# Kernel optimization log

Hardware: AMD Instinct MI355X
Metric: run time of the kernel (lower is better)

## Reference

```python
import math
import jax, jax.numpy as jnp
from jax import lax
import numpy as np

D_MODEL = 2048
BATCH = 4
SEQ = 2048
DEPTH = 1
DEC_BATCH = 128
DEC_SEQ = 4
PAST_LEN = 16384

N_HEADS_A = 8
HEAD_DK = 128
HEAD_DV = 128
QK_WIDTH = N_HEADS_A * HEAD_DK
V_WIDTH = N_HEADS_A * HEAD_DV
CONV_W = 4
CONV_CH = 2 * QK_WIDTH + V_WIDTH
CHUNK = 64
POOL_WINDOWS = (2, 4, 8, 16)
N_POOL_GROUPS = 4
POOL_WIDTH = D_MODEL // 2
POOL_GROUP = POOL_WIDTH // N_POOL_GROUPS
POOL_MAX = 16
D_FF = ((8 * D_MODEL + 3 * 256 - 1) // (3 * 256)) * 256
IN_SIZES = (QK_WIDTH, QK_WIDTH, V_WIDTH, V_WIDTH, N_HEADS_A, N_HEADS_A, POOL_WIDTH, D_MODEL, D_MODEL)
IN_WIDTH = 2 * QK_WIDTH + 2 * V_WIDTH + 2 * N_HEADS_A + POOL_WIDTH + 2 * D_MODEL
EPS = 1e-6


def rms_norm(x, gain):
    xf = x.astype(jnp.float32)
    y = xf * lax.rsqrt(jnp.mean(xf * xf, axis=-1, keepdims=True) + EPS)
    return (y * gain.astype(jnp.float32)).astype(x.dtype)


def l2_norm(x):
    xf = x.astype(jnp.float32)
    return xf * lax.rsqrt(jnp.sum(xf * xf, axis=-1, keepdims=True) + EPS)


def ada_modulate(h, shift, scale):
    return h * (1.0 + scale[:, None, :]) + shift[:, None, :]


def causal_conv_silu(x, buf, w):
    T = x.shape[1]
    xp = jnp.concatenate([buf.astype(x.dtype), x], axis=1)
    y = xp[:, 0:T] * w[0]
    for j in range(1, CONV_W):
        y = y + xp[:, j:j + T] * w[j]
    return jax.nn.silu(y), xp[:, -(CONV_W - 1):]


def gated_delta_chunked(q, k, v, g, beta, s0):
    B, T, H, DK = q.shape
    DV = v.shape[-1]
    C = CHUNK if T % CHUNK == 0 else T
    N = T // C

    def blk(t):
        t = t.reshape((B, N, C) + t.shape[2:])
        return jnp.moveaxis(t, 3, 2) if t.ndim == 5 else jnp.moveaxis(t, 3, 2)

    q = blk(q) * (DK ** -0.5)
    k = blk(k)
    v = blk(v)
    g = blk(g)
    beta = blk(beta)
    decay = jnp.cumsum(g, axis=-1)
    idx = jnp.arange(C)
    causal = idx[:, None] >= idx[None, :]
    strict = idx[:, None] > idx[None, :]
    diff = decay[..., :, None] - decay[..., None, :]
    lmask = jnp.where(causal, jnp.exp(jnp.where(causal, diff, 0.0)), 0.0)
    kb = k * beta[..., None]
    m = jnp.where(strict, jnp.einsum('bnhrd,bnhsd->bnhrs', kb, k) * lmask, 0.0)
    eye = jnp.eye(C, dtype=jnp.float32)
    tmat = lax.linalg.triangular_solve(eye + m, jnp.broadcast_to(eye, m.shape), left_side=True, lower=True, unit_diagonal=True)
    u_base = jnp.einsum('bnhrs,bnhsv->bnhrv', tmat, v * beta[..., None])
    w_dec = jnp.einsum('bnhrs,bnhsd->bnhrd', tmat, kb * jnp.exp(decay)[..., None])
    qk = jnp.einsum('bnhrd,bnhsd->bnhrs', q, k) * lmask
    last = decay[..., -1:]
    k_tail = k * jnp.exp(last - decay)[..., None]
    q_dec = q * jnp.exp(decay)[..., None]
    chunk_decay = jnp.exp(last[..., 0])
    xs = (u_base.swapaxes(0, 1), w_dec.swapaxes(0, 1), qk.swapaxes(0, 1), k_tail.swapaxes(0, 1), q_dec.swapaxes(0, 1), chunk_decay.swapaxes(0, 1))

    def step(s, inp):
        u_b, w_d, qk_c, k_t, q_d, cd = inp
        u = u_b - jnp.einsum('bhrd,bhdv->bhrv', w_d, s)
        o = jnp.einsum('bhrd,bhdv->bhrv', q_d, s) + jnp.einsum('bhrs,bhsv->bhrv', qk_c, u)
        s = s * cd[..., None, None] + jnp.einsum('bhrd,bhrv->bhdv', k_t, u)
        return s, o

    s_fin, o = lax.scan(step, s0, xs)
    o = jnp.transpose(o, (1, 0, 3, 2, 4)).reshape(B, T, H, DV)
    return o, s_fin


def multiscale_pool(x, buf, pos0):
    B, T, W = x.shape
    P = POOL_MAX - 1
    xp = jnp.concatenate([buf.astype(x.dtype), x], axis=1)
    cs = jnp.cumsum(xp.astype(jnp.float32), axis=1)
    cs = jnp.concatenate([jnp.zeros((B, 1, W), jnp.float32), cs], axis=1)
    pos = pos0 + jnp.arange(T)
    xf = x.astype(jnp.float32)
    outs = []
    for gi in range(N_POOL_GROUPS):
        w = POOL_WINDOWS[gi]
        lo, hi = gi * POOL_GROUP, (gi + 1) * POOL_GROUP
        s = cs[:, P + 1:P + 1 + T, lo:hi] - cs[:, P + 1 - w:P + 1 - w + T, lo:hi]
        cnt = jnp.minimum(w, pos + 1).astype(jnp.float32)
        outs.append(s / cnt[None, :, None] - xf[:, :, lo:hi])
    return jnp.concatenate(outs, axis=-1).astype(x.dtype), xp[:, -P:]


def token_mixers(u, conv_buf, s0, pool_buf, pos0, w_in, conv_w, a_log, dt_bias, o_norm_g, pool_w, pool_scale, w_proj_a, w_proj_b, w_out):
    B, T, _ = u.shape
    f32 = jnp.float32
    proj = u @ w_in
    splits = np.cumsum(IN_SIZES)[:-1].tolist()
    q, k, v, z, a, b, xpool, ga, gb = jnp.split(proj, splits, axis=-1)
    qkv, conv_new = causal_conv_silu(jnp.concatenate([q, k, v], axis=-1), conv_buf, conv_w)
    q, k, v = jnp.split(qkv, [QK_WIDTH, 2 * QK_WIDTH], axis=-1)
    q = l2_norm(q.reshape(B, T, N_HEADS_A, HEAD_DK))
    k = l2_norm(k.reshape(B, T, N_HEADS_A, HEAD_DK))
    v = v.reshape(B, T, N_HEADS_A, HEAD_DV).astype(f32)
    beta = jax.nn.sigmoid(b.astype(f32))
    g = -jnp.exp(a_log.astype(f32)) * jax.nn.softplus(a.astype(f32) + dt_bias.astype(f32))
    o, s_new = gated_delta_chunked(q, k, v, g, beta, s0.astype(f32))
    o = rms_norm(o, o_norm_g) * jax.nn.silu(z.reshape(B, T, N_HEADS_A, HEAD_DV).astype(f32))
    y_a = o.reshape(B, T, V_WIDTH).astype(u.dtype) @ w_proj_a
    y_p, pool_new = multiscale_pool(xpool, pool_buf, pos0)
    y_p = jnp.einsum('btgc,gcd->btgd', y_p.reshape(B, T, N_POOL_GROUPS, POOL_GROUP), pool_w).reshape(B, T, POOL_WIDTH) * pool_scale
    y_b = y_p @ w_proj_b
    merged = jax.nn.sigmoid(ga) * y_a + jax.nn.sigmoid(gb) * y_b
    return merged @ w_out, s_new.astype(s0.dtype), conv_new, pool_new


def decoder_layer(x, c, s0, conv_buf, pool_buf, pos0, w_ada, b_ada, norm1_g, w_in, conv_w, a_log, dt_bias, o_norm_g, pool_w, pool_scale, w_proj_a, w_proj_b, w_out, norm2_g, w_gate_up, w_down):
    mod = jax.nn.silu(c) @ w_ada + b_ada
    sh1, sc1, gt1, sh2, sc2, gt2 = jnp.split(mod, 6, axis=-1)
    u = ada_modulate(rms_norm(x, norm1_g), sh1, sc1)
    mix, s_new, conv_new, pool_new = token_mixers(u, conv_buf, s0, pool_buf, pos0, w_in, conv_w, a_log, dt_bias, o_norm_g, pool_w, pool_scale, w_proj_a, w_proj_b, w_out)
    x = x + gt1[:, None, :] * mix
    h = ada_modulate(rms_norm(x, norm2_g), sh2, sc2)
    gate, up = jnp.split(h @ w_gate_up, 2, axis=-1)
    x = x + gt2[:, None, :] * ((jax.nn.silu(gate) * up) @ w_down)
    return x, s_new, conv_new, pool_new


def setup_inputs(seed: int = 0) -> dict:
    key = jax.random.key(seed)
    ks = jax.random.split(key, 26)
    f32 = jnp.float32
    L = DEPTH

    def nrm(k, shape, s):
        return jax.random.normal(k, shape, f32) * s

    dt = jnp.exp(jax.random.uniform(ks[13], (L, N_HEADS_A), f32, math.log(1e-3), math.log(1e-1)))
    dt_bias = dt + jnp.log(-jnp.expm1(-dt))
    return {
        'x_prompt': nrm(ks[0], (BATCH, SEQ, D_MODEL), 1.0),
        'x_sample': nrm(ks[1], (DEC_BATCH, DEC_SEQ, D_MODEL), 1.0),
        'c_prompt': nrm(ks[2], (BATCH, D_MODEL), 1.0),
        'c_sample': nrm(ks[3], (DEC_BATCH, D_MODEL), 1.0),
        'state_delta': nrm(ks[4], (L, DEC_BATCH, N_HEADS_A, HEAD_DK, HEAD_DV), 0.1),
        'state_conv': nrm(ks[5], (L, DEC_BATCH, CONV_W - 1, CONV_CH), 1.0),
        'state_pool': nrm(ks[6], (L, DEC_BATCH, POOL_MAX - 1, POOL_WIDTH), 1.0),
        'w_ada': nrm(ks[7], (L, D_MODEL, 6 * D_MODEL), 0.5 * D_MODEL ** -0.5),
        'b_ada': nrm(ks[8], (L, 6 * D_MODEL), 0.01),
        'norm1_g': 1.0 + nrm(ks[9], (L, D_MODEL), 0.02),
        'w_in': nrm(ks[10], (L, D_MODEL, IN_WIDTH), D_MODEL ** -0.5),
        'conv_w': nrm(ks[11], (L, CONV_W, CONV_CH), CONV_W ** -0.5),
        'a_log': jnp.log(jax.random.uniform(ks[12], (L, N_HEADS_A), f32, 1.0, 16.0)),
        'dt_bias': dt_bias,
        'o_norm_g': 1.0 + nrm(ks[14], (L, HEAD_DV), 0.02),
        'pool_w': nrm(ks[15], (L, N_POOL_GROUPS, POOL_GROUP, POOL_GROUP), POOL_GROUP ** -0.5),
        'pool_scale': 1.0 + nrm(ks[16], (L, POOL_WIDTH), 0.1),
        'w_proj_a': nrm(ks[17], (L, V_WIDTH, D_MODEL), V_WIDTH ** -0.5),
        'w_proj_b': nrm(ks[18], (L, POOL_WIDTH, D_MODEL), POOL_WIDTH ** -0.5),
        'w_out': nrm(ks[19], (L, D_MODEL, D_MODEL), D_MODEL ** -0.5),
        'norm2_g': 1.0 + nrm(ks[20], (L, D_MODEL), 0.02),
        'w_gate_up': nrm(ks[21], (L, D_MODEL, 2 * D_FF), D_MODEL ** -0.5),
        'w_down': nrm(ks[22], (L, D_FF, D_MODEL), D_FF ** -0.5),
        'final_g': 1.0 + nrm(ks[23], (D_MODEL,), 0.02),
    }


def reference(x_prompt, x_sample, c_prompt, c_sample, state_delta, state_conv, state_pool, w_ada, b_ada, norm1_g, w_in, conv_w, a_log, dt_bias, o_norm_g, pool_w, pool_scale, w_proj_a, w_proj_b, w_out, norm2_g, w_gate_up, w_down, final_g):
    xp, xs = x_prompt, x_sample
    dp, cp, pp, ds, cs, ps = [], [], [], [], [], []
    for l in range(DEPTH):
        lw = (w_ada[l], b_ada[l], norm1_g[l], w_in[l], conv_w[l], a_log[l], dt_bias[l], o_norm_g[l], pool_w[l], pool_scale[l], w_proj_a[l], w_proj_b[l], w_out[l], norm2_g[l], w_gate_up[l], w_down[l])
        s0_p = jnp.zeros((BATCH, N_HEADS_A, HEAD_DK, HEAD_DV), state_delta.dtype)
        conv0_p = jnp.zeros((BATCH, CONV_W - 1, CONV_CH), xp.dtype)
        pool0_p = jnp.zeros((BATCH, POOL_MAX - 1, POOL_WIDTH), xp.dtype)
        xp, s_p, c_p, p_p = decoder_layer(xp, c_prompt, s0_p, conv0_p, pool0_p, 0, *lw)
        xs, s_s, c_s, p_s = decoder_layer(xs, c_sample, state_delta[l], state_conv[l], state_pool[l], PAST_LEN, *lw)
        dp.append(s_p); cp.append(c_p); pp.append(p_p)
        ds.append(s_s); cs.append(c_s); ps.append(p_s)
    y_prompt = rms_norm(xp, final_g)
    y_sample = rms_norm(xs, final_g)
    return (y_prompt, y_sample, jnp.stack(dp), jnp.stack(cp), jnp.stack(pp), jnp.stack(ds), jnp.stack(cs), jnp.stack(ps))
```

## Files before the change

kernel.hip:

```cpp
#include <hip/hip_runtime.h>
#include <hip/hip_cooperative_groups.h>
#include <cstdio>
#include <cstring>
namespace cg = cooperative_groups;

#ifndef MK_PER_PHASE
#define MK_PER_PHASE 0
#endif

#define LAS __attribute__((address_space(3)))
typedef unsigned short bf16_t;
typedef short bf16x8 __attribute__((ext_vector_type(8)));
typedef float f32x4 __attribute__((ext_vector_type(4)));
typedef float f32x2 __attribute__((ext_vector_type(2)));
typedef unsigned u32x4 __attribute__((ext_vector_type(4)));
typedef unsigned u32x2 __attribute__((ext_vector_type(2)));

constexpr int DM = 2048, TP = 8192, TS = 512, TT = 8704, NB = 132;
constexpr int NPROJ = 9472;
constexpr int DFF = 5632;
constexpr int MODW = 12288;
constexpr float EPS = 1e-6f;
constexpr int C_Q = 0, C_K = 1024, C_V = 2048, C_Z = 3072, C_XP = 4096, C_GA = 5120, C_GB = 7168, C_AB = 9216;
constexpr size_t O_Y = 0, O_DP = 17825792, O_CP = 18350080, O_PP = 18386944, O_DS = 18448384, O_CS = 35225600, O_PS = 36405248;
// ... 7 lines not shown
constexpr size_t WS_AADA = WS_PW + (size_t)1024 * 256 * 2;
constexpr size_t WS_MOD = WS_AADA + (size_t)256 * 2048 * 2;
constexpr size_t WS_G = WS_MOD + (size_t)NB * MODW * 4;
constexpr size_t WS_BETA = WS_G + (size_t)TT * 8 * 4;
constexpr size_t WS_CD = WS_BETA + (size_t)TT * 8 * 4;
constexpr size_t WS_U = WS_CD + 4096;
constexpr size_t WS_QN = WS_U + (size_t)TT * 2048 * 2;
constexpr size_t WS_KN = WS_QN + (size_t)TT * 1024 * 2;
constexpr size_t WS_VV = WS_KN + (size_t)TT * 1024 * 2;
constexpr size_t WS_YP = WS_VV + (size_t)TT * 1024 * 2;
constexpr size_t WS_WDC = WS_YP + (size_t)TT * 1024 * 2;
constexpr size_t WS_QD = WS_WDC + (size_t)1024 * 64 * 128 * 2;
constexpr size_t WS_KT = WS_QD + (size_t)1024 * 64 * 128 * 2;
constexpr size_t WS_QK = WS_KT + (size_t)1024 * 64 * 128 * 2;
constexpr size_t WS_PROJ = WS_QK + (size_t)1024 * 64 * 64 * 2;
constexpr size_t WS_END = WS_PROJ + (size_t)TT * NPROJ * 2;
constexpr size_t WS_PB10 = WS_PROJ;
constexpr size_t WS_PB13 = WS_PROJ + (size_t)TT * DFF * 2;
static_assert(WS_PB13 + (size_t)11 * TS * DM * 4 <= WS_END && (WS_PB13 % 256) == 0, "partials");
static_assert(WS_END + 16384 <= 501510720ull, "workspace too large");
static_assert((WS_PROJ % 256) == 0 && (WS_QK % 256) == 0 && (WS_U % 256) == 0, "align");

constexpr int LDS_BYTES = 147456;

struct Params {
    const float* in[24];
    float* out;
    unsigned char* ws;
    int ph_lo, ph_hi;
};

__device__ __forceinline__ float bf2f(unsigned short x) { return __uint_as_float(((unsigned)x) << 16); }
__device__ __forceinline__ unsigned short f2bf(float f) { unsigned u = __float_as_uint(f); u += 0x7FFFu + ((u >> 16) & 1u); return (unsigned short)(u >> 16); }
__device__ __forceinline__ unsigned pk2(float lo, float hi) { return (unsigned)f2bf(lo) | ((unsigned)f2bf(hi) << 16); }
__device__ __forceinline__ void unpack8(const u32x4 w, float* f) {
    f[0] = __uint_as_float(w.x << 16); f[1] = __uint_as_float(w.x & 0xffff0000u);
    f[2] = __uint_as_float(w.y << 16); f[3] = __uint_as_float(w.y & 0xffff0000u);
    f[4] = __uint_as_float(w.z << 16); f[5] = __uint_as_float(w.z & 0xffff0000u);
    f[6] = __uint_as_float(w.w << 16); f[7] = __uint_as_float(w.w & 0xffff0000u);
}
__device__ __forceinline__ u32x4 pack8(const float* f) { u32x4 w; w.x = pk2(f[0], f[1]); w.y = pk2(f[2], f[3]); w.z = pk2(f[4], f[5]); w.w = pk2(f[6], f[7]); return w; }
__device__ __forceinline__ float sigmoidf_(float x) { return 1.0f / (1.0f + __expf(-x)); }
__device__ __forceinline__ float siluf_(float x) { return x / (1.0f + __expf(-x)); }
__device__ __forceinline__ int bidx_of_row(int row) { return row < TP ? (row >> 11) : 4 + ((row - TP) >> 2); }

namespace pg8 {
constexpr int BM = 256, BK = 64, HALF = 128, HTB = HALF * BK * 2, STAGE_BYTES = 8 * HTB, NXCD = 8, WGM = 8;
__host__ __device__ __forceinline__ int lds_byte(int r, int c) { const int st = (r >> 4) * 2 + (c >> 5), rr = r & 15, cc = c & 31, ob = rr * 64 + cc * 2; return st * 1024 + (ob ^ (((ob >> 9) & 1) << 5)); }
__host__ __device__ __forceinline__ void stage_rc(int b, int& R, int& C) { const int st = b / 1024, sb = b % 1024, swz = sb ^ (((sb >> 9) & 1) << 5); R = (st >> 1) * 16 + swz / 64; C = (st & 1) * 32 + (swz % 64) / 2; }
__host__ __device__ __forceinline__ int perm32(int rho) { const int n = rho >> 4, i = rho & 15; return 8 * (i >> 2) + 4 * n + (i & 3); }

struct Unit { int pm, pn, kt0, nkt, piece; };
struct Gemm { const bf16_t* A; const bf16_t* Bt; int lda, ldb, K; size_t a_pn_off; };

__device__ __forceinline__ void tile_of(int wgid, int nM, int nN, Unit& u) {
    const int nwg = nM * nN;
    { const int q = nwg / NXCD, r = nwg % NXCD, xcd = wgid % NXCD, off = wgid / NXCD; wgid = (xcd < r ? xcd * (q + 1) : r * (q + 1) + (xcd - r) * q) + off; }
    const int nig = WGM * nN, gid = wgid / nig, fm = gid * WGM, gsz = (nM - fm) < WGM ? (nM - fm) : WGM;
    u.pm = fm + ((wgid % nig) % gsz); u.pn = (wgid % nig) / gsz;
}
struct StaticOrder {
    int nM, nN, nwg, G, c, ntk;
    __device__ __forceinline__ void init(int M, int N, int K, int G_, int c_) { nM = M / BM; nN = N / BM; nwg = nM * nN; G = G_; c = c_; ntk = K / BK; }
    __device__ __forceinline__ bool next(int i, Unit& u) const {
        const long L = (long)i * G + c; if (L >= nwg) return false;
        tile_of((int)L, nM, nN, u); u.kt0 = 0; u.nkt = ntk; u.piece = -1; return true;
    }
};
struct OneUnitOrder {
    int n, c, ntk;
    __device__ __forceinline__ bool next(int i, Unit& u) const { if (i != 0 || c >= n) return false; u.pm = 0; u.pn = c; u.kt0 = 0; u.nkt = ntk; u.piece = -1; return true; }
};
struct SplitOrder {
    int G, c, ntk, pk, npc;
    __device__ __forceinline__ bool next(int i, Unit& u) const {
        const int L = i * G + c;
        const bool full = L < 256;
        int fpm, fpn;
        { int wgid = full ? L : 0; const int xcd = wgid % NXCD, off = wgid / NXCD; wgid = xcd * 32 + off;
          const int nig = WGM * 8, gid = wgid / nig, fm = gid * WGM; fpm = fm + ((wgid % nig) % WGM); fpn = (wgid % nig) / WGM; }
        const int pidx = full ? 0 : L - 256, tile = pidx / npc, pc = pidx - tile * npc;
        u.pm = full ? fpm : 32 + (tile >> 3); u.pn = full ? fpn : (tile & 7); u.kt0 = full ? 0 : pc * pk; u.nkt = full ? ntk : pk; u.piece = full ? -1 : pc;
        return full || pidx < 16 * npc;
    }
};

template <class Epi, class Sched>
__device__ __forceinline__ void gemm_phase(LAS unsigned char* lds, const Gemm g, const Sched& S, const Epi& E) {
    const int tid = threadIdx.x, wid = __builtin_amdgcn_readfirstlane(tid >> 6), lane = tid & 63, wr = wid >> 2, wc = wid & 3, fr = lane & 15, fq = lane >> 4;
    unsigned voffA[2], voffB[2];
#pragma unroll
    for (int i = 0; i < 2; ++i) { int R, C; stage_rc(tid * 16 + i * 8192, R, C); const int Rb = Epi::PERM ? ((R & ~31) + perm32(R & 31)) : R;
        voffA[i] = (unsigned)(R * g.lda + C) * 2u; voffB[i] = (unsigned)(Rb * g.ldb + C) * 2u; }
    const size_t kstep = (size_t)(BK * 2);
    const size_t hstepA = (size_t)HALF * g.lda * 2, hstepB = (size_t)HALF * g.ldb * 2;
    const size_t tstepA = 2 * hstepA, tstepB = 2 * hstepB;
    const unsigned ldsw = (unsigned)wid * 1024u;
    const int aoff = lds_byte(wr * 64 + fr, fq * 8), boff = lds_byte(wc * 32 + fr, fq * 8);
#define PG8_SA(b, h) (((b) * 2 + (h)) * HTB)
#define PG8_SB(b, h) ((4 + (b) * 2 + (h)) * HTB)
#define PG8_STAGE(bufoff, gbase, voff) do { _Pragma("unroll") for (int _i = 0; _i < 2; ++_i) \
        __builtin_amdgcn_global_load_lds((const unsigned*)((const char*)(gbase) + (voff)[_i]), (LAS unsigned*)(lds + (bufoff) + ldsw + _i * 8192), 16, 0, 0); } while (0)
#define PG8_LDA(dst, b, h) do { _Pragma("unroll") for (int m = 0; m < 4; ++m) _Pragma("unroll") for (int k = 0; k < 2; ++k) dst[m][k] = *(const LAS bf16x8*)(lds + PG8_SA(b, h) + aoff + m * 2048 + k * 1024); } while (0)
#define PG8_LDB(dst, b, h) do { _Pragma("unroll") for (int n = 0; n < 2; ++n) _Pragma("unroll") for (int k = 0; k < 2; ++k) dst[n][k] = *(const LAS bf16x8*)(lds + PG8_SB(b, h) + boff + n * 2048 + k * 1024); } while (0)
#define PG8_MMA(ai, bj, At, Bt) do { __builtin_amdgcn_s_setprio(1); _Pragma("unroll") for (int m = 0; m < 4; ++m) _Pragma("unroll") for (int n = 0; n < 2; ++n) _Pragma("unroll") for (int k = 0; k < 2; ++k) \
        acc[ai][bj][m][n] = __builtin_amdgcn_mfma_f32_16x16x32_bf16(Bt[n][k], At[m][k], acc[ai][bj][m][n], 0, 0, 0); __builtin_amdgcn_s_setprio(0); } while (0)
#define PG8_WAIT_V(n) asm volatile("s_waitcnt vmcnt(" #n ")" ::: "memory")
#define PG8_WAIT_L(n) asm volatile("s_waitcnt lgkmcnt(" #n ")" ::: "memory")
#define PG8_BAR __builtin_amdgcn_s_barrier()
#define PG8_SCHED __builtin_amdgcn_sched_barrier(0)
    Unit cur, nxt; int ui = 0;
    if (!S.next(0, cur)) return;
    f32x4 acc[2][2][4][2];
#pragma unroll
    for (int a = 0; a < 2; ++a)
#pragma unroll
        for (int b = 0; b < 2; ++b)
#pragma unroll
            for (int m = 0; m < 4; ++m)
#pragma unroll
                for (int n = 0; n < 2; ++n) acc[a][b][m][n] = (f32x4){0.f, 0.f, 0.f, 0.f};
    bf16x8 At[4][2], B0[2][2], B1[2][2];
    const char* cA = (const char*)g.A + (size_t)cur.pm * tstepA + (size_t)cur.pn * g.a_pn_off + (size_t)cur.kt0 * kstep; const char* cB = (const char*)g.Bt + (size_t)cur.pn * tstepB + (size_t)cur.kt0 * kstep;
    PG8_STAGE(PG8_SB(0, 0), cB, voffB); PG8_STAGE(PG8_SA(0, 0), cA, voffA); PG8_STAGE(PG8_SB(0, 1), cB + hstepB, voffB); PG8_STAGE(PG8_SA(0, 1), cA + hstepA, voffA);
    if (wr == 1) PG8_BAR;
    PG8_WAIT_V(4); PG8_BAR;
    PG8_STAGE(PG8_SB(1, 0), cB + kstep, voffB); PG8_STAGE(PG8_SA(1, 0), cA + kstep, voffA); PG8_STAGE(PG8_SB(1, 1), cB + hstepB + kstep, voffB);
    PG8_WAIT_V(6); PG8_BAR;
    for (;;) {
        const bool has_next = S.next(ui + 1, nxt);
        const char* nA = has_next ? (const char*)g.A + (size_t)nxt.pm * tstepA + (size_t)nxt.pn * g.a_pn_off + (size_t)nxt.kt0 * kstep : cA; const char* nB = has_next ? (const char*)g.Bt + (size_t)nxt.pn * tstepB + (size_t)nxt.kt0 * kstep : cB;
        const int nt = cur.nkt;
#pragma unroll 1
        for (int t = 0; t < nt; t += 2) {
            const bool last = (t == nt - 2);
            const char* a1 = cA + (size_t)(t + 1) * kstep;
            const char* a2 = last ? nA : cA + (size_t)(t + 2) * kstep; const char* b2 = last ? nB : cB + (size_t)(t + 2) * kstep;
            const char* a3 = a2 + kstep; const char* b3 = b2 + kstep;
            PG8_LDB(B0, 0, 0); PG8_SCHED; PG8_LDA(At, 0, 0); PG8_STAGE(PG8_SA(1, 1), a1 + hstepA, voffA);
            PG8_WAIT_L(8); PG8_BAR; PG8_WAIT_L(0); PG8_MMA(0, 0, At, B0); PG8_BAR; PG8_SCHED;
            PG8_LDB(B1, 0, 1); PG8_STAGE(PG8_SB(0, 0), b2, voffB);
            PG8_BAR; PG8_WAIT_L(0); PG8_MMA(0, 1, At, B1); PG8_BAR;
            PG8_LDA(At, 0, 1); PG8_STAGE(PG8_SA(0, 0), a2, voffA);
            PG8_BAR; PG8_WAIT_L(0); PG8_MMA(1, 0, At, B0); PG8_BAR; PG8_SCHED;
            PG8_STAGE(PG8_SB(0, 1), b2 + hstepB, voffB);
            PG8_WAIT_V(6); PG8_BAR; PG8_MMA(1, 1, At, B1); PG8_BAR;
            PG8_LDB(B0, 1, 0); PG8_SCHED; PG8_LDA(At, 1, 0); PG8_STAGE(PG8_SA(0, 1), a2 + hstepA, voffA);
            PG8_WAIT_L(8); PG8_BAR; PG8_WAIT_L(0); PG8_MMA(0, 0, At, B0); PG8_BAR; PG8_SCHED;
            PG8_LDB(B1, 1, 1); PG8_STAGE(PG8_SB(1, 0), b3, voffB);
            PG8_BAR; PG8_WAIT_L(0); PG8_MMA(0, 1, At, B1); PG8_BAR;
            PG8_LDA(At, 1, 1); PG8_STAGE(PG8_SA(1, 0), a3, voffA);
            PG8_BAR; PG8_WAIT_L(0); PG8_MMA(1, 0, At, B0); PG8_BAR; PG8_SCHED;
            PG8_STAGE(PG8_SB(1, 1), b3 + hstepB, voffB);
            PG8_WAIT_V(6); PG8_BAR; PG8_MMA(1, 1, At, B1); PG8_BAR;
        }
        E(acc, cur, wr, wc, fr, fq);
        if (!has_next) break;
#pragma unroll
        for (int a = 0; a < 2; ++a)
#pragma unroll
            for (int b = 0; b < 2; ++b)
#pragma unroll
                for (int m = 0; m < 4; ++m)
#pragma unroll
                    for (int n = 0; n < 2; ++n) acc[a][b][m][n] = (f32x4){0.f, 0.f, 0.f, 0.f};
        cur = nxt; cA = nA; cB = nB; ++ui;
    }
    PG8_WAIT_V(0);
    if (wr == 0) PG8_BAR;
    PG8_BAR;
#undef PG8_SA
#undef PG8_SB
#undef PG8_STAGE
#undef PG8_LDA
#undef PG8_LDB
#undef PG8_MMA
#undef PG8_WAIT_V
#undef PG8_WAIT_L
#undef PG8_BAR
#undef PG8_SCHED
}

typedef f32x4 Acc[2][2][4][2];

struct EpiAda {
    static constexpr bool PERM = false, MID = false;
    float* C; const float* bias;
    __device__ __forceinline__ void operator()(const Acc& acc, const Unit& u, int wr, int wc, int fr, int fq) const {
        const int row0 = wr * 64 + fr, col0 = u.pn * BM + wc * 32 + 4 * fq;
#pragma unroll
        for (int ai = 0; ai < 2; ++ai)
#pragma unroll
            for (int m = 0; m < 4; ++m) { const int row = row0 + ai * HALF + m * 16; if (row < NB) {
#pragma unroll
                for (int bj = 0; bj < 2; ++bj)
#pragma unroll
                    for (int n = 0; n < 2; ++n) { const int c = col0 + bj * HALF + n * 16; *(f32x4*)(C + (size_t)row * MODW + c) = acc[ai][bj][m][n] + *(const f32x4*)(bias + c); } } }
    }
};
struct EpiBf16 {
    static constexpr bool PERM = true, MID = false;
    bf16_t* O; int ldc; int col_off; const float* scale;
    __device__ __forceinline__ void operator()(const Acc& acc, const Unit& u, int wr, int wc, int fr, int fq) const {
        const int row0 = u.pm * BM + wr * 64 + fr, col0 = u.pn * BM + wc * 32 + 8 * fq;
#pragma unroll
        for (int ai = 0; ai < 2; ++ai)
#pragma unroll
            for (int m = 0; m < 4; ++m) { bf16_t* rowp = O + (size_t)(row0 + ai * HALF + m * 16) * ldc + col_off + col0;
#pragma unroll
                for (int bj = 0; bj < 2; ++bj) { f32x4 v0 = acc[ai][bj][m][0], v1 = acc[ai][bj][m][1];
                    if (scale) { v0 *= *(const f32x4*)(scale + col0 + bj * HALF); v1 *= *(const f32x4*)(scale + col0 + bj * HALF + 4); }
                    u32x4 w; w.x = pk2(v0[0], v0[1]); w.y = pk2(v0[2], v0[3]); w.z = pk2(v1[0], v1[1]); w.w = pk2(v1[2], v1[3]);
                    *(u32x4*)(rowp + bj * HALF) = w; }
                if (scale) asm volatile("" ::: "memory"); }
    }
};
struct EpiG1 {
    static constexpr bool PERM = true, MID = false;
    float* T1; const bf16_t* proj;
    __device__ __forceinline__ void operator()(const Acc& acc, const Unit& u, int wr, int wc, int fr, int fq) const {
        const int row0 = u.pm * BM + wr * 64 + fr, col0 = u.pn * BM + wc * 32 + 8 * fq;
#pragma unroll
        for (int ai = 0; ai < 2; ++ai)
#pragma unroll
            for (int m = 0; m < 4; ++m) { const size_t row = (size_t)(row0 + ai * HALF + m * 16); const bf16_t* pr = proj + row * NPROJ + col0;
#pragma unroll
                for (int bj = 0; bj < 2; ++bj) { float ga[8]; unpack8(*(const u32x4*)(pr + C_GA + bj * HALF), ga); f32x4 v0, v1;
#pragma unroll
                    for (int j = 0; j < 4; ++j) { v0[j] = acc[ai][bj][m][0][j] * __builtin_amdgcn_rcpf(1.0f + __expf(-ga[j])); v1[j] = acc[ai][bj][m][1][j] * __builtin_amdgcn_rcpf(1.0f + __expf(-ga[4 + j])); }
                    float* o = T1 + row * DM + col0 + bj * HALF; *(f32x4*)o = v0; *(f32x4*)(o + 4) = v1; }
                }
    }
};
struct EpiG2 {
    static constexpr bool PERM = true, MID = false;
    bf16_t* O; const float* T1; const bf16_t* proj;
    __device__ __forceinline__ void operator()(const Acc& acc, const Unit& u, int wr, int wc, int fr, int fq) const {
        const int row0 = u.pm * BM + wr * 64 + fr, col0 = u.pn * BM + wc * 32 + 8 * fq;
#pragma unroll
        for (int ai = 0; ai < 2; ++ai)
#pragma unroll
            for (int m = 0; m < 4; ++m) { const size_t row = (size_t)(row0 + ai * HALF + m * 16); const bf16_t* pr = proj + row * NPROJ + col0;
#pragma unroll
                for (int bj = 0; bj < 2; ++bj) { float gb[8], v[8]; unpack8(*(const u32x4*)(pr + C_GB + bj * HALF), gb);
                    const float* t = T1 + row * DM + col0 + bj * HALF; const f32x4 t0 = *(const f32x4*)t, t1 = *(const f32x4*)(t + 4);
#pragma unroll
                    for (int j = 0; j < 4; ++j) { v[j] = t0[j] + acc[ai][bj][m][0][j] * __builtin_amdgcn_rcpf(1.0f + __expf(-gb[j])); v[4 + j] = t1[j] + acc[ai][bj][m][1][j] * __builtin_amdgcn_rcpf(1.0f + __expf(-gb[4 + j])); }
                    *(u32x4*)(O + row * DM + col0 + bj * HALF) = pack8(v); }
                if (m & 1) asm volatile("" ::: "memory"); }
    }
};
struct EpiRes {
    static constexpr bool PERM = false, MID = false;
    float* X1; const float* x0p; const float* x0s; const float* gate; float* PB;
    __device__ __forceinline__ void operator()(const Acc& acc, const Unit& u, int wr, int wc, int fr, int fq) const {
        const int row0 = u.pm * BM + wr * 64 + fr, col0 = u.pn * BM + wc * 32 + 4 * fq;
        if (u.piece >= 0) {
            float* pb = PB + (size_t)u.piece * TS * DM;
#pragma unroll
            for (int ai = 0; ai < 2; ++ai)
#pragma unroll
                for (int m = 0; m < 4; ++m) { float* orow = pb + (size_t)(row0 + ai * HALF + m * 16 - TP) * DM;
#pragma unroll
                    for (int bj = 0; bj < 2; ++bj)
#pragma unroll
                        for (int n = 0; n < 2; ++n) *(f32x4*)(orow + col0 + bj * HALF + n * 16) = acc[ai][bj][m][n]; }
            return;
        }
#pragma unroll
        for (int ai = 0; ai < 2; ++ai)
#pragma unroll
            for (int m = 0; m < 4; ++m) { const int row = row0 + ai * HALF + m * 16; const int b = bidx_of_row(row);
                const float* xr = (row < TP) ? x0p + (size_t)row * DM : x0s + (size_t)(row - TP) * DM; const float* gr = gate + (size_t)b * MODW; float* orow = X1 + (size_t)row * DM;
#pragma unroll
                for (int bj = 0; bj < 2; ++bj)
#pragma unroll
                    for (int n = 0; n < 2; ++n) { const int c = col0 + bj * HALF + n * 16; const f32x4 xv = *(const f32x4*)(xr + c), gv = *(const f32x4*)(gr + c);
                        *(f32x4*)(orow + c) = xv + gv * acc[ai][bj][m][n]; } }
    }
};
struct EpiGU {
    static constexpr bool PERM = true, MID = false;
    bf16_t* O;
    __device__ __forceinline__ void operator()(const Acc& acc, const Unit& u, int wr, int wc, int fr, int fq) const {
        const int row0 = u.pm * BM + wr * 64 + fr, col0 = u.pn * HALF + wc * 32 + 8 * fq;
#pragma unroll
        for (int ai = 0; ai < 2; ++ai)
#pragma unroll
            for (int m = 0; m < 4; ++m) { float v[8];
#pragma unroll
                for (int n = 0; n < 2; ++n)
#pragma unroll
                    for (int j = 0; j < 4; ++j) { const float gt = acc[ai][0][m][n][j]; v[4 * n + j] = gt * __builtin_amdgcn_rcpf(1.0f + __expf(-gt)) * acc[ai][1][m][n][j]; }
                *(u32x4*)(O + (size_t)(row0 + ai * HALF + m * 16) * DFF + col0) = pack8(v); }
    }
};
}

struct TJob { const float* src; bf16_t* dst; int ld_src, K, Nout, ld_dst, map, pad; };
__device__ __forceinline__ int map_col(int map, int n) {
    if (map == 1) { if (n < 4096) return n; if (n < 5120) return 4112 + (n - 4096); if (n < 9216) return 5136 + (n - 5120); if (n < 9232) return 4096 + (n - 9216); return -1; }
    if (map == 2) { const int pn = n >> 8, w = n & 255; return w < 128 ? 128 * pn + w : DFF + 128 * pn + (w - 128); }
    return n;
}
__device__ __forceinline__ void tjob_load(const TJob& j, int tile, f32x4 (&v)[4]) {
    const int tid = threadIdx.x, nkt = j.K >> 7, tn = tile / nkt, tk = tile - tn * nkt;
    const int n = tn * 64 + (tid & 15) * 4, kr = tid >> 4, col = map_col(j.map, n);
#pragma unroll
    for (int i = 0; i < 4; ++i) v[i] = col >= 0 ? __builtin_nontemporal_load((const f32x4*)(j.src + (size_t)(tk * 128 + kr + 32 * i) * j.ld_src + col)) : (f32x4){0.f, 0.f, 0.f, 0.f};
}
__device__ __forceinline__ void tjob_store(const TJob& j, int tile, const f32x4 (&v)[4], LAS float* s) {
    const int tid = threadIdx.x, nkt = j.K >> 7, tn = tile / nkt, tk = tile - tn * nkt;
    const int nq = tid & 15, kr = tid >> 4;
    __syncthreads();
#pragma unroll
// ... 977 lines not shown

constexpr size_t WS_BAR = WS_END;
constexpr int LDS_ST_OFF = LDS_BYTES - 16;
struct KArgs { Params p; TJob jobs[11]; };
constexpr int N_PHASES = 15;
#ifndef PH_MASK
#define PH_MASK 0xFFFF
#endif
#ifndef DUP_MASK
#define DUP_MASK 0
#endif

__global__ void __launch_bounds__(512, 2) fwd_megakernel(KArgs ka) {
    extern __shared__ __attribute__((aligned(16))) unsigned char lds_raw[];
    LAS unsigned char* lds = (LAS unsigned char*)lds_raw;
    const Params& p = ka.p;
    const int bid = blockIdx.x, nblk = gridDim.x;
    unsigned char* ws = p.ws;
    const int lo = p.ph_lo, hi = p.ph_hi;
    if (threadIdx.x < 4) ((LAS unsigned*)(lds + LDS_ST_OFF))[threadIdx.x] = 0u;
    __syncthreads();
    if (hi > 1000) cg::this_grid().sync();
    XcdBarrier xbar = xcd_barrier_post((unsigned*)(ws + WS_BAR), (volatile LAS unsigned*)(lds + LDS_ST_OFF));
#define IN(k) ((PH_MASK & (1 << (k))) && lo <= (k) && (k) < hi)
#define SEAM(k) do { if (lo <= (k) && (k) + 1 < hi) xcd_barrier(xbar); } while (0)
    if (IN(0)) for (int rep = 0; rep <= ((DUP_MASK >> 0) & 1); ++rep) {
            bf16_t* aada = (bf16_t*)(ws + WS_AADA);
            for (int idx = bid * 512 + threadIdx.x; idx < 256 * 2048; idx += nblk * 512) { const int row = idx >> 11, col = idx & 2047;
                const float v = row < 4 ? siluf_(p.in[2][row * 2048 + col]) : (row < NB ? siluf_(p.in[3][(row - 4) * 2048 + col]) : 0.f); aada[idx] = f2bf(v); }
            transpose_jobs(ka.jobs, 1, bid, nblk, lds);
        }
    SEAM(0);
    if (IN(1)) for (int rep = 0; rep <= ((DUP_MASK >> 1) & 1); ++rep) {
            if (bid < 48) { pg8::Gemm g{(const bf16_t*)(ws + WS_AADA), (const bf16_t*)(ws + WS_PROJ), 2048, 2048, 2048, 0}; pg8::OneUnitOrder S{48, bid, 32}; pg8::EpiAda E{(float*)(ws + WS_MOD), p.in[8]}; pg8::gemm_phase(lds, g, S, E); }
            else { transpose_jobs(ka.jobs + 1, 1, bid - 48, nblk - 48, lds); transpose_jobs(ka.jobs + 4, 7, bid - 48, nblk - 48, lds); }
        }
    SEAM(1);
    if (IN(2)) for (int rep = 0; rep <= ((DUP_MASK >> 2) & 1); ++rep) norm_phase<0>(p, bid, nblk);
    SEAM(2);
    if (IN(3)) for (int rep = 0; rep <= ((DUP_MASK >> 3) & 1); ++rep) { pg8::Gemm g{(const bf16_t*)(ws + WS_U), (const bf16_t*)(ws + WS_WIN), 2048, 2048, 2048, 0}; pg8::StaticOrder S; S.init(TT, NPROJ, 2048, nblk, bid); pg8::EpiBf16 E{(bf16_t*)(ws + WS_PROJ), NPROJ, 0, nullptr}; pg8::gemm_phase(lds, g, S, E); }
    SEAM(3);
    if (IN(4)) for (int rep = 0; rep <= ((DUP_MASK >> 4) & 1); ++rep) mixer_prep_phase(p, bid, nblk);
    SEAM(4);
    if (IN(5)) for (int rep = 0; rep <= ((DUP_MASK >> 5) & 1); ++rep) chunk_prep_phase(p, bid, nblk, lds);
    SEAM(5);
    if (IN(6)) for (int rep = 0; rep <= ((DUP_MASK >> 6) & 1); ++rep) scan_phase(p, bid, nblk, lds);
    SEAM(6);
    if (IN(7)) for (int rep = 0; rep <= ((DUP_MASK >> 7) & 1); ++rep) { onorm_phase(p, bid, nblk);
            pg8::Gemm g{(const bf16_t*)(ws + WS_YP), (const bf16_t*)(ws + WS_PW), 1024, 256, 256, 512}; pg8::StaticOrder S; S.init(TT, 1024, 256, nblk, bid); pg8::EpiBf16 E{(bf16_t*)(ws + WS_U), DM, 1024, p.in[16]}; pg8::gemm_phase(lds, g, S, E); }
    SEAM(7);
    if (IN(8)) for (int rep = 0; rep <= ((DUP_MASK >> 8) & 1); ++rep) { pg8::Gemm g{(const bf16_t*)(ws + WS_U), (const bf16_t*)(ws + WS_WAB), 2048, 2048, 1024, 0}; pg8::StaticOrder S; S.init(TT, 2048, 1024, nblk, bid); pg8::EpiG1 E{p.out + O_Y, (const bf16_t*)(ws + WS_PROJ)}; pg8::gemm_phase(lds, g, S, E);
            if (rep == 0) { if (nblk <= 16) transpose_jobs(ka.jobs + 2, 1, bid, nblk, lds); else if (bid >= 16) transpose_jobs(ka.jobs + 2, 1, bid - 16, nblk - 16, lds); } }
    SEAM(8);
    if (IN(9)) for (int rep = 0; rep <= ((DUP_MASK >> 9) & 1); ++rep) { pg8::Gemm g{(const bf16_t*)(ws + WS_U) + 1024, (const bf16_t*)(ws + WS_WAB) + 1024, 2048, 2048, 1024, 0}; pg8::StaticOrder S; S.init(TT, 2048, 1024, nblk, bid); pg8::EpiG2 E{(bf16_t*)(ws + WS_QN), p.out + O_Y, (const bf16_t*)(ws + WS_PROJ)}; pg8::gemm_phase(lds, g, S, E);
            if (rep == 0) { if (nblk <= 16) transpose_jobs(ka.jobs + 3, 1, bid, nblk, lds); else if (bid >= 16) transpose_jobs(ka.jobs + 3, 1, bid - 16, nblk - 16, lds); } }
    SEAM(9);
    if (IN(10)) for (int rep = 0; rep <= ((DUP_MASK >> 10) & 1); ++rep) { pg8::Gemm g{(const bf16_t*)(ws + WS_QN), (const bf16_t*)(ws + WS_WO), 2048, 2048, 2048, 0}; pg8::SplitOrder S{nblk, bid, 32, 4, 8}; pg8::EpiRes E{p.out + O_Y, p.in[0], p.in[1], (const float*)(ws + WS_MOD) + 4096, (float*)(ws + WS_PB10)}; pg8::gemm_phase(lds, g, S, E); }
    SEAM(10);
    if (IN(11)) for (int rep = 0; rep <= ((DUP_MASK >> 11) & 1); ++rep) norm_phase<1>(p, bid, nblk);
    SEAM(11);
    if (IN(12)) for (int rep = 0; rep <= ((DUP_MASK >> 12) & 1); ++rep) { pg8::Gemm g{(const bf16_t*)(ws + WS_U), (const bf16_t*)(ws + WS_WGU), 2048, 2048, 2048, 0}; pg8::StaticOrder S; S.init(TT, 11264, 2048, nblk, bid); pg8::EpiGU E{(bf16_t*)(ws + WS_PROJ)}; pg8::gemm_phase(lds, g, S, E); }
    SEAM(12);
    if (IN(13)) for (int rep = 0; rep <= ((DUP_MASK >> 13) & 1); ++rep) { pg8::Gemm g{(const bf16_t*)(ws + WS_PROJ), (const bf16_t*)(ws + WS_WD), DFF, DFF, DFF, 0}; pg8::SplitOrder S{nblk, bid, 88, 8, 11}; pg8::EpiRes E{p.out + O_Y, p.out + O_Y, p.out + O_Y + (size_t)TP * DM, (const float*)(ws + WS_MOD) + 10240, (float*)(ws + WS_PB13)}; pg8::gemm_phase(lds, g, S, E); }
    SEAM(13);
    if (IN(14)) for (int rep = 0; rep <= ((DUP_MASK >> 14) & 1); ++rep) norm_phase<2>(p, bid, nblk);
    SEAM(14);
}

extern "C" void kernel_launch(void* const* d_in, const int* in_sizes, int n_in, void* d_out, int out_size, void* d_ws, size_t ws_size, hipStream_t stream) {
    static int grid = 0;
    if (grid == 0) {
        if (n_in != 24 || ws_size < WS_BAR + XCD_BAR_WORDS * 4) { fprintf(stderr, "kernel_launch: unexpected n_in %d / ws_size %zu (need %zu)\n", n_in, ws_size, (size_t)WS_END); grid = -1; return; }
        int dev = 0, cus = 0, per_cu = 0;
        hipGetDevice(&dev); hipDeviceGetAttribute(&cus, hipDeviceAttributeMultiprocessorCount, dev);
        if (hipFuncSetAttribute((const void*)fwd_megakernel, hipFuncAttributeMaxDynamicSharedMemorySize, LDS_BYTES) != hipSuccess) { fprintf(stderr, "kernel_launch: hipFuncSetAttribute failed\n"); grid = -1; return; }
        if (hipOccupancyMaxActiveBlocksPerMultiprocessor(&per_cu, (const void*)fwd_megakernel, 512, LDS_BYTES) != hipSuccess || per_cu < 1) { fprintf(stderr, "kernel_launch: occupancy query says %d\n", per_cu); per_cu = 1; }
        (void)hipGetLastError();
        grid = cus > 0 ? cus : 256;
        if (grid < 64) grid = 64;
    }
    if (grid < 0) return;
    if (hipMemsetAsync((unsigned char*)d_ws + WS_BAR, 0, XCD_BAR_WORDS * 4, stream) != hipSuccess) { fprintf(stderr, "kernel_launch: memset failed\n"); return; }
    KArgs ka; memset(&ka, 0, sizeof(ka));
    for (int i = 0; i < 24; ++i) ka.p.in[i] = (const float*)d_in[i];
    ka.p.out = (float*)d_out; ka.p.ws = (unsigned char*)d_ws;
    unsigned char* ws = (unsigned char*)d_ws;
    auto setjob = [&](int i, const void* src, void* dst, int ld_src, int K, int Nout, int ld_dst, int map) { TJob& j = ka.jobs[i]; j.src = (const float*)src; j.dst = (bf16_t*)dst; j.ld_src = ld_src; j.K = K; j.Nout = Nout; j.ld_dst = ld_dst; j.map = map; j.pad = 0; };
    setjob(0, d_in[7], ws + WS_PROJ, MODW, 2048, MODW, 2048, 0);
    setjob(1, d_in[10], ws + WS_WIN, 9232, 2048, NPROJ, 2048, 1);
    setjob(2, d_in[21], ws + WS_WGU, 2 * DFF, 2048, 2 * DFF, 2048, 2);
    setjob(3, d_in[22], ws + WS_WD, 2048, DFF, 2048, DFF, 0);
    setjob(4, d_in[19], ws + WS_WO, 2048, 2048, 2048, 2048, 0);
    setjob(5, d_in[17], ws + WS_WAB, 2048, 1024, 2048, 2048, 0);
    setjob(6, d_in[18], ws + WS_WAB + 1024 * 2, 2048, 1024, 2048, 2048, 0);
    for (int g = 0; g < 4; ++g) setjob(7 + g, (const float*)d_in[15] + g * 65536, ws + WS_PW + (size_t)g * 65536 * 2, 256, 256, 256, 256, 0);
#if MK_PER_PHASE
// ... 9 lines not shown
```

Before: 1.548 ms.

## Fuse the two gate-projection GEMMs into one diagonal-block GEMM phase

Replaces the two consecutive projection GEMM phases (proj_a and proj_b, each with its own epilogue and grid barrier) with a single phase. That phase reads interleaved half-tiles of A and B through custom half/tile strides and computes only the diagonal MMA quadrants. Its epilogue combines both gated products into the bf16 output directly, dropping one grid-wide barrier and the fp32 intermediate round trip through the output buffer. It also moves one transpose job earlier into phase 7 and switches bf16 packing to the hardware convert. The cost is a more intricate stride/indexing scheme and skipped MMAs that must match the layout exactly.

```diff
diff --git a/kernel.hip b/kernel.hip
--- a/kernel.hip
+++ b/kernel.hip
@@ -63,7 +63,8 @@
 
 __device__ __forceinline__ float bf2f(unsigned short x) { return __uint_as_float(((unsigned)x) << 16); }
 __device__ __forceinline__ unsigned short f2bf(float f) { unsigned u = __float_as_uint(f); u += 0x7FFFu + ((u >> 16) & 1u); return (unsigned short)(u >> 16); }
-__device__ __forceinline__ unsigned pk2(float lo, float hi) { return (unsigned)f2bf(lo) | ((unsigned)f2bf(hi) << 16); }
+typedef __bf16 bf16x2_hw __attribute__((ext_vector_type(2)));
+__device__ __forceinline__ unsigned pk2(float lo, float hi) { const f32x2 v = {lo, hi}; const bf16x2_hw b = __builtin_convertvector(v, bf16x2_hw); return __builtin_bit_cast(unsigned, b); }
 __device__ __forceinline__ void unpack8(const u32x4 w, float* f) {
     f[0] = __uint_as_float(w.x << 16); f[1] = __uint_as_float(w.x & 0xffff0000u);
     f[2] = __uint_as_float(w.y << 16); f[3] = __uint_as_float(w.y & 0xffff0000u);
@@ -82,7 +83,7 @@
 __host__ __device__ __forceinline__ int perm32(int rho) { const int n = rho >> 4, i = rho & 15; return 8 * (i >> 2) + 4 * n + (i & 3); }
 
 struct Unit { int pm, pn, kt0, nkt, piece; };
-struct Gemm { const bf16_t* A; const bf16_t* Bt; int lda, ldb, K; size_t a_pn_off; };
+struct Gemm { const bf16_t* A; const bf16_t* Bt; int lda, ldb, K; size_t a_pn_off; size_t a_half, b_half, a_tile, b_tile; };
 
 __device__ __forceinline__ void tile_of(int wgid, int nM, int nN, Unit& u) {
     const int nwg = nM * nN;
@@ -101,6 +102,13 @@
 struct OneUnitOrder {
     int n, c, ntk;
     __device__ __forceinline__ bool next(int i, Unit& u) const { if (i != 0 || c >= n) return false; u.pm = 0; u.pn = c; u.kt0 = 0; u.nkt = ntk; u.piece = -1; return true; }
+};
+struct DoubleOrder {
+    int G, c;
+    __device__ __forceinline__ bool next(int i, Unit& u) const {
+        const int L = (i >> 1) * G + c, half = i & 1; const bool ok = L < 272;
+        tile_of(ok ? L : 0, 34, 8, u); u.kt0 = 16 * half; u.nkt = 16; u.piece = half; return ok;
+    }
 };
 struct SplitOrder {
     int G, c, ntk, pk, npc;
@@ -124,8 +132,8 @@
     for (int i = 0; i < 2; ++i) { int R, C; stage_rc(tid * 16 + i * 8192, R, C); const int Rb = Epi::PERM ? ((R & ~31) + perm32(R & 31)) : R;
         voffA[i] = (unsigned)(R * g.lda + C) * 2u; voffB[i] = (unsigned)(Rb * g.ldb + C) * 2u; }
     const size_t kstep = (size_t)(BK * 2);
-    const size_t hstepA = (size_t)HALF * g.lda * 2, hstepB = (size_t)HALF * g.ldb * 2;
-    const size_t tstepA = 2 * hstepA, tstepB = 2 * hstepB;
+    const size_t hstepA = g.a_half ? g.a_half : (size_t)HALF * g.lda * 2, hstepB = g.b_half ? g.b_half : (size_t)HALF * g.ldb * 2;
+    const size_t tstepA = g.a_tile ? g.a_tile : (size_t)BM * g.lda * 2, tstepB = g.b_tile ? g.b_tile : (size_t)BM * g.ldb * 2;
     const unsigned ldsw = (unsigned)wid * 1024u;
     const int aoff = lds_byte(wr * 64 + fr, fq * 8), boff = lds_byte(wc * 32 + fr, fq * 8);
 #define PG8_SA(b, h) (((b) * 2 + (h)) * HTB)
@@ -171,17 +179,17 @@
             PG8_LDB(B0, 0, 0); PG8_SCHED; PG8_LDA(At, 0, 0); PG8_STAGE(PG8_SA(1, 1), a1 + hstepA, voffA);
             PG8_WAIT_L(8); PG8_BAR; PG8_WAIT_L(0); PG8_MMA(0, 0, At, B0); PG8_BAR; PG8_SCHED;
             PG8_LDB(B1, 0, 1); PG8_STAGE(PG8_SB(0, 0), b2, voffB);
-            PG8_BAR; PG8_WAIT_L(0); PG8_MMA(0, 1, At, B1); PG8_BAR;
+            PG8_BAR; PG8_WAIT_L(0); if constexpr (!Epi::DIAG) PG8_MMA(0, 1, At, B1); PG8_BAR;
             PG8_LDA(At, 0, 1); PG8_STAGE(PG8_SA(0, 0), a2, voffA);
-            PG8_BAR; PG8_WAIT_L(0); PG8_MMA(1, 0, At, B0); PG8_BAR; PG8_SCHED;
+            PG8_BAR; PG8_WAIT_L(0); if constexpr (!Epi::DIAG) PG8_MMA(1, 0, At, B0); PG8_BAR; PG8_SCHED;
             PG8_STAGE(PG8_SB(0, 1), b2 + hstepB, voffB);
             PG8_WAIT_V(6); PG8_BAR; PG8_MMA(1, 1, At, B1); PG8_BAR;
             PG8_LDB(B0, 1, 0); PG8_SCHED; PG8_LDA(At, 1, 0); PG8_STAGE(PG8_SA(0, 1), a2 + hstepA, voffA);
             PG8_WAIT_L(8); PG8_BAR; PG8_WAIT_L(0); PG8_MMA(0, 0, At, B0); PG8_BAR; PG8_SCHED;
             PG8_LDB(B1, 1, 1); PG8_STAGE(PG8_SB(1, 0), b3, voffB);
-            PG8_BAR; PG8_WAIT_L(0); PG8_MMA(0, 1, At, B1); PG8_BAR;
+            PG8_BAR; PG8_WAIT_L(0); if constexpr (!Epi::DIAG) PG8_MMA(0, 1, At, B1); PG8_BAR;
             PG8_LDA(At, 1, 1); PG8_STAGE(PG8_SA(1, 0), a3, voffA);
-            PG8_BAR; PG8_WAIT_L(0); PG8_MMA(1, 0, At, B0); PG8_BAR; PG8_SCHED;
+            PG8_BAR; PG8_WAIT_L(0); if constexpr (!Epi::DIAG) PG8_MMA(1, 0, At, B0); PG8_BAR; PG8_SCHED;
             PG8_STAGE(PG8_SB(1, 1), b3 + hstepB, voffB);
             PG8_WAIT_V(6); PG8_BAR; PG8_MMA(1, 1, At, B1); PG8_BAR;
         }
@@ -215,7 +223,7 @@
 typedef f32x4 Acc[2][2][4][2];
 
 struct EpiAda {
-    static constexpr bool PERM = false, MID = false;
+    static constexpr bool PERM = false, MID = false, DIAG = false;
     float* C; const float* bias;
     __device__ __forceinline__ void operator()(const Acc& acc, const Unit& u, int wr, int wc, int fr, int fq) const {
         const int row0 = wr * 64 + fr, col0 = u.pn * BM + wc * 32 + 4 * fq;
@@ -230,7 +238,7 @@
     }
 };
 struct EpiBf16 {
-    static constexpr bool PERM = true, MID = false;
+    static constexpr bool PERM = true, MID = false, DIAG = false;
     bf16_t* O; int ldc; int col_off; const float* scale;
     __device__ __forceinline__ void operator()(const Acc& acc, const Unit& u, int wr, int wc, int fr, int fq) const {
         const int row0 = u.pm * BM + wr * 64 + fr, col0 = u.pn * BM + wc * 32 + 8 * fq;
@@ -247,7 +255,7 @@
     }
 };
 struct EpiG1 {
-    static constexpr bool PERM = true, MID = false;
+    static constexpr bool PERM = true, MID = false, DIAG = false;
     float* T1; const bf16_t* proj;
     __device__ __forceinline__ void operator()(const Acc& acc, const Unit& u, int wr, int wc, int fr, int fq) const {
         const int row0 = u.pm * BM + wr * 64 + fr, col0 = u.pn * BM + wc * 32 + 8 * fq;
@@ -264,7 +272,7 @@
     }
 };
 struct EpiG2 {
-    static constexpr bool PERM = true, MID = false;
+    static constexpr bool PERM = true, MID = false, DIAG = false;
     bf16_t* O; const float* T1; const bf16_t* proj;
     __device__ __forceinline__ void operator()(const Acc& acc, const Unit& u, int wr, int wc, int fr, int fq) const {
         const int row0 = u.pm * BM + wr * 64 + fr, col0 = u.pn * BM + wc * 32 + 8 * fq;
@@ -281,8 +289,28 @@
                 if (m & 1) asm volatile("" ::: "memory"); }
     }
 };
+struct EpiG12 {
+    static constexpr bool PERM = true, MID = false, DIAG = false;
+    EpiG1 e1; EpiG2 e2;
+    __device__ __forceinline__ void operator()(const Acc& acc, const Unit& u, int wr, int wc, int fr, int fq) const { if (u.piece == 0) e1(acc, u, wr, wc, fr, fq); else e2(acc, u, wr, wc, fr, fq); }
+};
+struct EpiDiag {
+    static constexpr bool PERM = true, MID = false, DIAG = true;
+    bf16_t* O; const bf16_t* proj;
+    __device__ __forceinline__ void operator()(const Acc& acc, const Unit& u, int wr, int wc, int fr, int fq) const {
+        const int row0 = u.pm * HALF + wr * 64 + fr, col0 = u.pn * HALF + wc * 32 + 8 * fq;
+#pragma unroll
+        for (int m = 0; m < 4; ++m) { const size_t row = (size_t)(row0 + m * 16); const bf16_t* pr = proj + row * NPROJ + col0;
+            float ga[8], gb[8], v[8]; unpack8(*(const u32x4*)(pr + C_GA), ga); unpack8(*(const u32x4*)(pr + C_GB), gb);
+#pragma unroll
+            for (int n = 0; n < 2; ++n)
+#pragma unroll
+                for (int j = 0; j < 4; ++j) v[4 * n + j] = acc[0][0][m][n][j] * __builtin_amdgcn_rcpf(1.0f + __expf(-ga[4 * n + j])) + acc[1][1][m][n][j] * __builtin_amdgcn_rcpf(1.0f + __expf(-gb[4 * n + j]));
+            *(u32x4*)(O + row * DM + col0) = pack8(v); }
+    }
+};
 struct EpiRes {
-    static constexpr bool PERM = false, MID = false;
+    static constexpr bool PERM = false, MID = false, DIAG = false;
     float* X1; const float* x0p; const float* x0s; const float* gate; float* PB;
     __device__ __forceinline__ void operator()(const Acc& acc, const Unit& u, int wr, int wc, int fr, int fq) const {
         const int row0 = u.pm * BM + wr * 64 + fr, col0 = u.pn * BM + wc * 32 + 4 * fq;
@@ -311,7 +339,7 @@
     }
 };
 struct EpiGU {
-    static constexpr bool PERM = true, MID = false;
+    static constexpr bool PERM = true, MID = false, DIAG = false;
     bf16_t* O;
     __device__ __forceinline__ void operator()(const Acc& acc, const Unit& u, int wr, int wc, int fr, int fq) const {
         const int row0 = u.pm * BM + wr * 64 + fr, col0 = u.pn * HALF + wc * 32 + 8 * fq;
@@ -1355,13 +1383,13 @@
         }
     SEAM(0);
     if (IN(1)) for (int rep = 0; rep <= ((DUP_MASK >> 1) & 1); ++rep) {
-            if (bid < 48) { pg8::Gemm g{(const bf16_t*)(ws + WS_AADA), (const bf16_t*)(ws + WS_PROJ), 2048, 2048, 2048, 0}; pg8::OneUnitOrder S{48, bid, 32}; pg8::EpiAda E{(float*)(ws + WS_MOD), p.in[8]}; pg8::gemm_phase(lds, g, S, E); }
+            if (bid < 48) { pg8::Gemm g{(const bf16_t*)(ws + WS_AADA), (const bf16_t*)(ws + WS_PROJ), 2048, 2048, 2048, 0, 0, 0, 0, 0}; pg8::OneUnitOrder S{48, bid, 32}; pg8::EpiAda E{(float*)(ws + WS_MOD), p.in[8]}; pg8::gemm_phase(lds, g, S, E); }
             else { transpose_jobs(ka.jobs + 1, 1, bid - 48, nblk - 48, lds); transpose_jobs(ka.jobs + 4, 7, bid - 48, nblk - 48, lds); }
         }
     SEAM(1);
     if (IN(2)) for (int rep = 0; rep <= ((DUP_MASK >> 2) & 1); ++rep) norm_phase<0>(p, bid, nblk);
     SEAM(2);
-    if (IN(3)) for (int rep = 0; rep <= ((DUP_MASK >> 3) & 1); ++rep) { pg8::Gemm g{(const bf16_t*)(ws + WS_U), (const bf16_t*)(ws + WS_WIN), 2048, 2048, 2048, 0}; pg8::StaticOrder S; S.init(TT, NPROJ, 2048, nblk, bid); pg8::EpiBf16 E{(bf16_t*)(ws + WS_PROJ), NPROJ, 0, nullptr}; pg8::gemm_phase(lds, g, S, E); }
+    if (IN(3)) for (int rep = 0; rep <= ((DUP_MASK >> 3) & 1); ++rep) { pg8::Gemm g{(const bf16_t*)(ws + WS_U), (const bf16_t*)(ws + WS_WIN), 2048, 2048, 2048, 0, 0, 0, 0, 0}; pg8::StaticOrder S; S.init(TT, NPROJ, 2048, nblk, bid); pg8::EpiBf16 E{(bf16_t*)(ws + WS_PROJ), NPROJ, 0, nullptr}; pg8::gemm_phase(lds, g, S, E); }
     SEAM(3);
     if (IN(4)) for (int rep = 0; rep <= ((DUP_MASK >> 4) & 1); ++rep) mixer_prep_phase(p, bid, nblk);
     SEAM(4);
@@ -1370,21 +1398,21 @@
     if (IN(6)) for (int rep = 0; rep <= ((DUP_MASK >> 6) & 1); ++rep) scan_phase(p, bid, nblk, lds);
     SEAM(6);
     if (IN(7)) for (int rep = 0; rep <= ((DUP_MASK >> 7) & 1); ++rep) { onorm_phase(p, bid, nblk);
-            pg8::Gemm g{(const bf16_t*)(ws + WS_YP), (const bf16_t*)(ws + WS_PW), 1024, 256, 256, 512}; pg8::StaticOrder S; S.init(TT, 1024, 256, nblk, bid); pg8::EpiBf16 E{(bf16_t*)(ws + WS_U), DM, 1024, p.in[16]}; pg8::gemm_phase(lds, g, S, E); }
+            pg8::Gemm g{(const bf16_t*)(ws + WS_YP), (const bf16_t*)(ws + WS_PW), 1024, 256, 256, 512, 0, 0, 0, 0}; pg8::StaticOrder S; S.init(TT, 1024, 256, nblk, bid); pg8::EpiBf16 E{(bf16_t*)(ws + WS_U), DM, 1024, p.in[16]}; pg8::gemm_phase(lds, g, S, E);
+            if (rep == 0) { if (nblk <= 136) transpose_jobs(ka.jobs + 3, 1, bid, nblk, lds); else if (bid >= 136) transpose_jobs(ka.jobs + 3, 1, bid - 136, nblk - 136, lds); } }
     SEAM(7);
-    if (IN(8)) for (int rep = 0; rep <= ((DUP_MASK >> 8) & 1); ++rep) { pg8::Gemm g{(const bf16_t*)(ws + WS_U), (const bf16_t*)(ws + WS_WAB), 2048, 2048, 1024, 0}; pg8::StaticOrder S; S.init(TT, 2048, 1024, nblk, bid); pg8::EpiG1 E{p.out + O_Y, (const bf16_t*)(ws + WS_PROJ)}; pg8::gemm_phase(lds, g, S, E);
-            if (rep == 0) { if (nblk <= 16) transpose_jobs(ka.jobs + 2, 1, bid, nblk, lds); else if (bid >= 16) transpose_jobs(ka.jobs + 2, 1, bid - 16, nblk - 16, lds); } }
-    SEAM(8);
-    if (IN(9)) for (int rep = 0; rep <= ((DUP_MASK >> 9) & 1); ++rep) { pg8::Gemm g{(const bf16_t*)(ws + WS_U) + 1024, (const bf16_t*)(ws + WS_WAB) + 1024, 2048, 2048, 1024, 0}; pg8::StaticOrder S; S.init(TT, 2048, 1024, nblk, bid); pg8::EpiG2 E{(bf16_t*)(ws + WS_QN), p.out + O_Y, (const bf16_t*)(ws + WS_PROJ)}; pg8::gemm_phase(lds, g, S, E);
-            if (rep == 0) { if (nblk <= 16) transpose_jobs(ka.jobs + 3, 1, bid, nblk, lds); else if (bid >= 16) transpose_jobs(ka.jobs + 3, 1, bid - 16, nblk - 16, lds); } }
+    if (IN(8)) for (int rep = 0; rep <= ((DUP_MASK >> 8) & 1); ++rep) {
+            pg8::Gemm g{(const bf16_t*)(ws + WS_U), (const bf16_t*)(ws + WS_WAB), 2048, 2048, 1024, 0, 2048, 2048, (size_t)128 * 2048 * 2, (size_t)128 * 2048 * 2}; pg8::StaticOrder S; S.init(68 * 256, 16 * 256, 1024, nblk, bid);
+            pg8::EpiDiag E{(bf16_t*)(ws + WS_QN), (const bf16_t*)(ws + WS_PROJ)}; pg8::gemm_phase(lds, g, S, E);
+            if (rep == 0) transpose_jobs(ka.jobs + 2, 1, bid, nblk, lds); }
     SEAM(9);
-    if (IN(10)) for (int rep = 0; rep <= ((DUP_MASK >> 10) & 1); ++rep) { pg8::Gemm g{(const bf16_t*)(ws + WS_QN), (const bf16_t*)(ws + WS_WO), 2048, 2048, 2048, 0}; pg8::SplitOrder S{nblk, bid, 32, 4, 8}; pg8::EpiRes E{p.out + O_Y, p.in[0], p.in[1], (const float*)(ws + WS_MOD) + 4096, (float*)(ws + WS_PB10)}; pg8::gemm_phase(lds, g, S, E); }
+    if (IN(10)) for (int rep = 0; rep <= ((DUP_MASK >> 10) & 1); ++rep) { pg8::Gemm g{(const bf16_t*)(ws + WS_QN), (const bf16_t*)(ws + WS_WO), 2048, 2048, 2048, 0, 0, 0, 0, 0}; pg8::SplitOrder S{nblk, bid, 32, 4, 8}; pg8::EpiRes E{p.out + O_Y, p.in[0], p.in[1], (const float*)(ws + WS_MOD) + 4096, (float*)(ws + WS_PB10)}; pg8::gemm_phase(lds, g, S, E); }
     SEAM(10);
     if (IN(11)) for (int rep = 0; rep <= ((DUP_MASK >> 11) & 1); ++rep) norm_phase<1>(p, bid, nblk);
     SEAM(11);
-    if (IN(12)) for (int rep = 0; rep <= ((DUP_MASK >> 12) & 1); ++rep) { pg8::Gemm g{(const bf16_t*)(ws + WS_U), (const bf16_t*)(ws + WS_WGU), 2048, 2048, 2048, 0}; pg8::StaticOrder S; S.init(TT, 11264, 2048, nblk, bid); pg8::EpiGU E{(bf16_t*)(ws + WS_PROJ)}; pg8::gemm_phase(lds, g, S, E); }
+    if (IN(12)) for (int rep = 0; rep <= ((DUP_MASK >> 12) & 1); ++rep) { pg8::Gemm g{(const bf16_t*)(ws + WS_U), (const bf16_t*)(ws + WS_WGU), 2048, 2048, 2048, 0, 0, 0, 0, 0}; pg8::StaticOrder S; S.init(TT, 11264, 2048, nblk, bid); pg8::EpiGU E{(bf16_t*)(ws + WS_PROJ)}; pg8::gemm_phase(lds, g, S, E); }
     SEAM(12);
-    if (IN(13)) for (int rep = 0; rep <= ((DUP_MASK >> 13) & 1); ++rep) { pg8::Gemm g{(const bf16_t*)(ws + WS_PROJ), (const bf16_t*)(ws + WS_WD), DFF, DFF, DFF, 0}; pg8::SplitOrder S{nblk, bid, 88, 8, 11}; pg8::EpiRes E{p.out + O_Y, p.out + O_Y, p.out + O_Y + (size_t)TP * DM, (const float*)(ws + WS_MOD) + 10240, (float*)(ws + WS_PB13)}; pg8::gemm_phase(lds, g, S, E); }
+    if (IN(13)) for (int rep = 0; rep <= ((DUP_MASK >> 13) & 1); ++rep) { pg8::Gemm g{(const bf16_t*)(ws + WS_PROJ), (const bf16_t*)(ws + WS_WD), DFF, DFF, DFF, 0, 0, 0, 0, 0}; pg8::SplitOrder S{nblk, bid, 88, 8, 11}; pg8::EpiRes E{p.out + O_Y, p.out + O_Y, p.out + O_Y + (size_t)TP * DM, (const float*)(ws + WS_MOD) + 10240, (float*)(ws + WS_PB13)}; pg8::gemm_phase(lds, g, S, E); }
     SEAM(13);
     if (IN(14)) for (int rep = 0; rep <= ((DUP_MASK >> 14) & 1); ++rep) norm_phase<2>(p, bid, nblk);
     SEAM(14);
```

New measurement: 1.499 ms. 3.2% less time.
